# Optimization experiments

Hardware: AMD Instinct MI355X
Metric: run time of the kernel (lower is better)

The kernel has to match this reference:

```python
import jax, jax.numpy as jnp
from jax import lax

D_MODEL = 1024
BATCH = 8
SEQ = 4096
DEPTH = 2

GRID_W = 64
CTX_LEN = 256
N_EVEN = (DEPTH + 1) // 2
N_ODD = DEPTH // 2
RMS_EPS = 1e-6

HEAD_DIM = 64
CONV_CH = D_MODEL // 2
CONV_K = 3
ATT_Q_HEADS = (D_MODEL // 2) // HEAD_DIM
ATT_KV_HEADS = ATT_Q_HEADS // 4
ATT_GROUP = ATT_Q_HEADS // ATT_KV_HEADS
ATT_Q_DIM = ATT_Q_HEADS * HEAD_DIM
ATT_KV_DIM = ATT_KV_HEADS * HEAD_DIM
IN_SPLITS = (CONV_CH, 2 * CONV_CH, 3 * CONV_CH, 3 * CONV_CH + ATT_Q_DIM, 3 * CONV_CH + ATT_Q_DIM + ATT_KV_DIM)
IN_PROJ_DIM = 3 * CONV_CH + ATT_Q_DIM + 2 * ATT_KV_DIM
Q_BLOCK = 128
ATT_SCALE = HEAD_DIM ** -0.5
ROPE_THETA = 10000.0
ROPE_AXIS_DIM = HEAD_DIM // 2

RWKV_HEAD = 64
RWKV_HEADS = D_MODEL // RWKV_HEAD
DECAY_LORA = 64
ICLR_LORA = 64
GATE_LORA = 128
GN_EPS = 64e-5
L2_EPS = 1e-12

PEER_HEADS = 8
PEER_NKEYS = 128
PEER_EXPERTS = PEER_NKEYS * PEER_NKEYS
PEER_TOPK = 16
PEER_QDIM = 256
PEER_HALF = PEER_QDIM // 2
PEER_CHUNK = 128


def rms_norm(x, gain):
    xf = x.astype(jnp.float32)
    y = xf * lax.rsqrt(jnp.mean(xf * xf, axis=-1, keepdims=True) + RMS_EPS)
    return (y * gain.astype(jnp.float32)).astype(x.dtype)


def modulate(x, shift, scale):
    return x * (1 + scale) + shift


def rope_2d_tables(seq_len):
    t = jnp.arange(seq_len, dtype=jnp.int32)
    row = (t // GRID_W).astype(jnp.float32)
    col = (t % GRID_W).astype(jnp.float32)
    inv_freq = ROPE_THETA ** (-jnp.arange(0, ROPE_AXIS_DIM, 2, dtype=jnp.float32) / ROPE_AXIS_DIM)
    ang = jnp.concatenate([row[:, None] * inv_freq, col[:, None] * inv_freq], axis=-1)
    return jnp.cos(ang), jnp.sin(ang)


def apply_rope(x, cos, sin):
    shp = x.shape
    xf = x.astype(jnp.float32).reshape(shp[:-1] + (shp[-1] // 2, 2))
    x1, x2 = xf[..., 0], xf[..., 1]
    bshape = (cos.shape[0],) + (1,) * (x.ndim - 3) + (cos.shape[1],)
    c, s = cos.reshape(bshape), sin.reshape(bshape)
    out = jnp.stack([x1 * c - x2 * s, x1 * s + x2 * c], axis=-1)
    return out.reshape(shp).astype(x.dtype)


def short_conv(x, w):
    T = x.shape[1]
    pad = CONV_K // 2
    xp = jnp.pad(x, ((0, 0), (pad, pad), (0, 0)))
    return sum(xp[:, j:j + T] * w[j] for j in range(CONV_K))


def block_attention(q, k, v):
    B, T = q.shape[:2]
    nb = T // Q_BLOCK
    qb = jnp.moveaxis(q.reshape(B, nb, Q_BLOCK, ATT_KV_HEADS, ATT_GROUP, HEAD_DIM), 1, 0)

    def one_block(qblk):
        s = jnp.einsum('bqkgd,bskd->bkgqs', qblk, k, preferred_element_type=jnp.float32) * ATT_SCALE
        p = jax.nn.softmax(s, axis=-1).astype(v.dtype)
        return jnp.einsum('bkgqs,bskd->bqkgd', p, v)

    out = lax.map(one_block, qb)
    return jnp.moveaxis(out, 0, 1).reshape(B, T, ATT_Q_DIM)


def conv_attn_mixer(xn_c, xn_l, w_in, conv_w, q_gain, k_gain, w_out, rope_cos, rope_sin, need_ctx_out):
    B, S, _ = xn_l.shape
    L = xn_c.shape[1]
    h_l, gb_l, gc_l, q_l, k_l, v_l = jnp.split(xn_l @ w_in, IN_SPLITS, axis=-1)
    h_c, gb_c, gc_c, q_c, k_c, v_c = jnp.split(xn_c @ w_in, IN_SPLITS, axis=-1)
    k_l = apply_rope(rms_norm(k_l.reshape(B, S, ATT_KV_HEADS, HEAD_DIM), k_gain), rope_cos, rope_sin)
    k_c = rms_norm(k_c.reshape(B, L, ATT_KV_HEADS, HEAD_DIM), k_gain)
    v_l = v_l.reshape(B, S, ATT_KV_HEADS, HEAD_DIM)
    v_c = v_c.reshape(B, L, ATT_KV_HEADS, HEAD_DIM)
    q_l = apply_rope(rms_norm(q_l.reshape(B, S, ATT_Q_HEADS, HEAD_DIM), q_gain), rope_cos, rope_sin)
    att_l = block_attention(q_l.reshape(B, S, ATT_KV_HEADS, ATT_GROUP, HEAD_DIM),
                            jnp.concatenate([k_c, k_l], axis=1), jnp.concatenate([v_c, v_l], axis=1))
    conv_l = gb_l * short_conv(gc_l * h_l, conv_w)
    y_l = jnp.concatenate([conv_l, att_l], axis=-1) @ w_out
    y_c = None
    if need_ctx_out:
        q_c = rms_norm(q_c.reshape(B, L, ATT_Q_HEADS, HEAD_DIM), q_gain)
        att_c = block_attention(q_c.reshape(B, L, ATT_KV_HEADS, ATT_GROUP, HEAD_DIM), k_c, v_c)
        conv_c = gb_c * short_conv(gc_c * h_c, conv_w)
        y_c = jnp.concatenate([conv_c, att_c], axis=-1) @ w_out
    return y_l, y_c


def shift_latent(x):
    B, S, D = x.shape
    rows = S // GRID_W
    q = D // 4
    g = x.reshape(B, rows, GRID_W, D)
    left = jnp.pad(g[:, :, :-1, 0:q], ((0, 0), (0, 0), (1, 0), (0, 0)))
    right = jnp.pad(g[:, :, 1:, q:2 * q], ((0, 0), (0, 0), (0, 1), (0, 0)))
    up = jnp.pad(g[:, :-1, :, 2 * q:3 * q], ((0, 0), (1, 0), (0, 0), (0, 0)))
    down = jnp.pad(g[:, 1:, :, 3 * q:], ((0, 0), (0, 1), (0, 0), (0, 0)))
    return jnp.concatenate([left, right, up, down], axis=-1).reshape(B, S, D)


def shift_context(x):
    h = x.shape[-1] // 2
    prev = jnp.pad(x[:, :-1, :h], ((0, 0), (1, 0), (0, 0)))
    nxt = jnp.pad(x[:, 1:, h:], ((0, 0), (0, 1), (0, 0)))
    return jnp.concatenate([prev, nxt], axis=-1)


def _heads(t):
    return t.reshape(t.shape[0], t.shape[1], RWKV_HEADS, RWKV_HEAD)


def rwkv_project(xn, shifted, mu, w_r, w_k, w_v, g1, g2, k_k, k_a, w0, w1, w2, a0, a1, a2):
    f32 = jnp.float32
    xx = shifted - xn
    xr, xw, xk, xv, xa, xg = [xn + xx * mu[m] for m in range(6)]
    r = xr @ w_r
    k = xk @ w_k
    v = xv @ w_v
    g = jax.nn.sigmoid(xg @ g1) @ g2
    kk = _heads((k * k_k).astype(f32))
    kk = kk * lax.rsqrt(jnp.sum(kk * kk, axis=-1, keepdims=True) + L2_EPS)
    per_dir = []
    for d in range(2):
        logw = -jax.nn.softplus(-(w0[d] + jnp.tanh(xw @ w1[d]) @ w2[d]).astype(f32)) - 0.5
        decay = jnp.exp(-jnp.exp(logw))
        a = jax.nn.sigmoid((a0[d] + (xa @ a1[d]) @ a2[d]).astype(f32))
        kd = k.astype(f32) * (1 + (a - 1) * k_a)
        per_dir.append((_heads(decay), _heads(a), _heads(kd)))
    return _heads(r.astype(f32)), _heads(v.astype(f32)), g, kk, per_dir


def wkv_scan(r, decay, k, v, kk, a, state0, reverse, need_out):
    tm = lambda t: jnp.swapaxes(t, 0, 1)

    def step(S, inp):
        r_t, w_t, k_t, v_t, kk_t, a_t = inp
        sa = jnp.einsum('bhij,bhj->bhi', S, -kk_t)
        S = S * w_t[:, :, None, :] + sa[..., :, None] * (kk_t * a_t)[..., None, :] + v_t[..., :, None] * k_t[..., None, :]
        y = jnp.einsum('bhij,bhj->bhi', S, r_t) if need_out else None
        return S, y

    s_fin, ys = lax.scan(step, state0, (tm(r), tm(decay), tm(k), tm(v), tm(kk), tm(a)), reverse=reverse)
    return s_fin, (tm(ys) if need_out else None)


def rwkv7_bidir(xn_c, xn_l, mu, w_r, w_k, w_v, w_o, g1, g2, k_k, k_a, r_k, w0, w1, w2, a0, a1, a2, gn_w, gn_b, need_ctx_out):
    r_c, v_c, g_c, kk_c, dirs_c = rwkv_project(xn_c, shift_context(xn_c), mu, w_r, w_k, w_v, g1, g2, k_k, k_a, w0, w1, w2, a0, a1, a2)
    r_l, v_l, g_l, kk_l, dirs_l = rwkv_project(xn_l, shift_latent(xn_l), mu, w_r, w_k, w_v, g1, g2, k_k, k_a, w0, w1, w2, a0, a1, a2)
    B = xn_l.shape[0]
    state0 = jnp.zeros((B, RWKV_HEADS, RWKV_HEAD, RWKV_HEAD), jnp.float32)
    ys_l, ys_c = [], []
    for d, rev in enumerate((False, True)):
        dec_c, a_c, kd_c = dirs_c[d]
        s_ctx, y_cd = wkv_scan(r_c, dec_c, kd_c, v_c, kk_c, a_c, state0, rev, need_ctx_out)
        dec_l, a_l, kd_l = dirs_l[d]
        _, y_ld = wkv_scan(r_l, dec_l, kd_l, v_l, kk_l, a_l, s_ctx, rev, True)
        ys_l.append(y_ld)
        ys_c.append(y_cd)

    def readout(y_sum, r, v, g, k_sum):
        Bq, Tq = y_sum.shape[:2]
        mean = jnp.mean(y_sum, axis=-1, keepdims=True)
        var = jnp.mean(jnp.square(y_sum - mean), axis=-1, keepdims=True)
        yn = ((y_sum - mean) * lax.rsqrt(var + GN_EPS)).reshape(Bq, Tq, D_MODEL) * gn_w + gn_b
        bonus = (jnp.sum(r * k_sum * r_k, axis=-1, keepdims=True) * v).reshape(Bq, Tq, D_MODEL)
        return ((yn + bonus).astype(g.dtype) * g) @ w_o

    y_l = readout(ys_l[0] + ys_l[1], r_l, v_l, g_l, dirs_l[0][2] + dirs_l[1][2])
    y_c = None
    if need_ctx_out:
        y_c = readout(ys_c[0] + ys_c[1], r_c, v_c, g_c, dirs_c[0][2] + dirs_c[1][2])
    return y_l, y_c


def peer_ffn(xn, w_q, sub_keys, u_tab, v_tab):
    B, T, D = xn.shape
    chunks = xn.reshape(-1, PEER_CHUNK, D)

    def chunk_fn(xc):
        n = xc.shape[0]
        q = (xc @ w_q).reshape(n, PEER_HEADS, 2, PEER_HALF)
        s = jnp.einsum('nhpd,hpkd->nhpk', q, sub_keys, preferred_element_type=jnp.float32)
        s1, i1 = lax.top_k(s[:, :, 0], PEER_TOPK)
        s2, i2 = lax.top_k(s[:, :, 1], PEER_TOPK)
        cand_s = (s1[..., :, None] + s2[..., None, :]).reshape(n, PEER_HEADS, PEER_TOPK * PEER_TOPK)
        cand_i = (i1[..., :, None] * PEER_NKEYS + i2[..., None, :]).reshape(n, PEER_HEADS, PEER_TOPK * PEER_TOPK)
        top_s, pos = lax.top_k(cand_s, PEER_TOPK)
        idx = jnp.take_along_axis(cand_i, pos, axis=-1)
        gate = jax.nn.softmax(top_s, axis=-1)
        u = u_tab[idx]
        v = v_tab[idx]
        act = jax.nn.gelu(jnp.einsum('nd,nhkd->nhk', xc, u, preferred_element_type=jnp.float32), approximate=False)
        return jnp.einsum('nhk,nhkd->nd', (gate * act).astype(v.dtype), v)

    return lax.map(chunk_fn, chunks).reshape(B, T, D)


def setup_inputs(seed: int = 0) -> dict:
    key = jax.random.key(seed)
    ks = list(jax.random.split(key, 40))
    it = iter(ks)
    D = D_MODEL

    def nrm(shape, scale):
        return scale * jax.random.normal(next(it), shape, jnp.float32)

    inp = {}
    inp['x'] = nrm((BATCH, SEQ, D), 1.0)
    inp['c'] = nrm((BATCH, D), 1.0)
# ... rest of the reference not shown
```

## Files before the change

### kernel.hip

```cpp
#include <hip/hip_runtime.h>
#include <hip/hip_cooperative_groups.h>
#include <cstdio>
namespace cg = cooperative_groups;

#ifndef N_LAUNCH_MODE
#define N_LAUNCH_MODE 0
#endif

typedef unsigned short u16;
typedef unsigned char u8;
typedef __attribute__((ext_vector_type(8))) short bf16x8;
typedef __attribute__((ext_vector_type(16))) float f32x16;

#define NT 512
#define TTOK 34816
#define NLAT 32768
#define DM 1024
#define LDSS 72
#define LDS_BYTES 149504
#define NPHASE 22
#ifndef REPEAT_MASK
#define REPEAT_MASK 0
#endif
#ifndef PHASE_MASK
// ... 910 lines not shown
__device__ __forceinline__ void phase_peer_act(const P& p, const u16* XN2, const char* tab, const int* IDX, const float* GATE, float* COEF, int ntok, char* lds) {
  const int tid = tid_(), lane = tid & 63, wave = tid >> 6;
  int* le = (int*)(lds + wave * 1536);
  float* lg = (float*)(le + 128);
  int* ls = le + 256;
  const int part = blockIdx.x & 7;
  const int wv = (blockIdx.x >> 3) * 8 + wave, nwv = (gridDim.x >> 3) * 8;
  const float* SU = (const float*)(tab + TAB_SU);
  const float* SV = (const float*)(tab + TAB_SV);
  const int q = lane >> 4;
  const bool hi = (lane & 32) != 0, b4 = (lane & 16) != 0;
  int i0 = 0, i1 = 0; float g0 = 0.f, g1 = 0.f; uint4 x0 = make_uint4(0, 0, 0, 0), x1 = x0;
  if (wv < ntok) {
    i0 = IDX[(size_t)wv * 128 + lane]; i1 = IDX[(size_t)wv * 128 + 64 + lane];
    g0 = GATE[(size_t)wv * 128 + lane]; g1 = GATE[(size_t)wv * 128 + 64 + lane];
    const u16* xr = XN2 + (size_t)wv * DM + lane * 16;
    x0 = *(const uint4*)xr; x1 = *(const uint4*)(xr + 8);
  }
  for (int tok = wv; tok < ntok; tok += nwv) {
    int ni0 = 0, ni1 = 0; float ng0 = 0.f, ng1 = 0.f; uint4 nx0 = make_uint4(0, 0, 0, 0), nx1 = nx0;
    const int nt = tok + nwv;
    if (nt < ntok) {
      ni0 = IDX[(size_t)nt * 128 + lane]; ni1 = IDX[(size_t)nt * 128 + 64 + lane];
      ng0 = GATE[(size_t)nt * 128 + lane]; ng1 = GATE[(size_t)nt * 128 + 64 + lane];
      const u16* xr = XN2 + (size_t)nt * DM + lane * 16;
      nx0 = *(const uint4*)xr; nx1 = *(const uint4*)(xr + 8);
    }
    const bool s0 = (i0 >> 11) == part, s1 = (i1 >> 11) == part;
    const unsigned long long m0 = __ballot(s0), m1 = __ballot(s1);
    const int c0 = __popcll(m0), cnt = c0 + __popcll(m1);
    const int p0 = __builtin_amdgcn_mbcnt_hi((unsigned)(m0 >> 32), __builtin_amdgcn_mbcnt_lo((unsigned)m0, 0));
    const int p1 = c0 + __builtin_amdgcn_mbcnt_hi((unsigned)(m1 >> 32), __builtin_amdgcn_mbcnt_lo((unsigned)m1, 0));
    if (s0) { le[p0] = i0; lg[p0] = g0; ls[p0] = lane; }
    if (s1) { le[p1] = i1; lg[p1] = g1; ls[p1] = 64 + lane; }
    const int cntp = (cnt + 3) & ~3;
    if (lane < cntp - cnt) { le[cnt + lane] = part << 11; lg[cnt + lane] = 0.f; ls[cnt + lane] = -1; }
    const f2 xf0 = f2{bflo(x0.x), bfhi(x0.x)}, xf1 = f2{bflo(x0.y), bfhi(x0.y)}, xf2 = f2{bflo(x0.z), bfhi(x0.z)}, xf3 = f2{bflo(x0.w), bfhi(x0.w)};
    const f2 xf4 = f2{bflo(x1.x), bfhi(x1.x)}, xf5 = f2{bflo(x1.y), bfhi(x1.y)}, xf6 = f2{bflo(x1.z), bfhi(x1.z)}, xf7 = f2{bflo(x1.w), bfhi(x1.w)};
    for (int base = 0; base < cntp; base += 24) {
      uint4 w[24];
      const int evl = le[base + (lane < 24 ? lane : 0)];
#pragma unroll
      for (int gq = 0; gq < 6; ++gq) {
        if (base + 4 * gq < cntp) {
#pragma unroll
          for (int k = 0; k < 4; ++k) {
            int e = __builtin_amdgcn_readlane(evl, 4 * gq + k);
            w[4 * gq + k] = *(const uint4*)(tab + (size_t)e * 1024 + lane * 16);
          }
        } else {
#pragma unroll
          for (int k = 0; k < 4; ++k) w[4 * gq + k] = make_uint4(0, 0, 0, 0);
        }
      }
#pragma unroll
      for (int gq = 0; gq < 6; ++gq) {
        if (base + 4 * gq < cntp) {
          float d0 = DOT16(w[4 * gq]), d1 = DOT16(w[4 * gq + 1]), d2 = DOT16(w[4 * gq + 2]), d3 = DOT16(w[4 * gq + 3]);
          float kA = swapsum32(d0, d2), kB = swapsum32(d1, d3);
          float kC = swapsum16(kA, kB);
          kC = red16(kC);
          const int j = base + 4 * gq + q;
          const int e = le[j]; const float gt = lg[j]; const int slot = ls[j];
          float act = kC * SU[e];
          float coef = gt * 0.5f * act * (1.f + erff(act * 0.70710678118654752f)) * SV[e];
          if ((lane & 15) == 0 && slot >= 0) COEF[(size_t)tok * 128 + slot] = coef;
        }
      }
    }
    i0 = ni0; i1 = ni1; g0 = ng0; g1 = ng1; x0 = nx0; x1 = nx1;
  }
}

__device__ __forceinline__ void phase_peer_sum(const P& p, int layer, const char* tab, const int* IDX, const float* COEF, int ntok, float* dummy_dst) {
  const int tid = tid_(), lane = tid & 63, wave = tid >> 6;
  const int sl = blockIdx.x & 7;
  const int wv = (blockIdx.x >> 3) * 8 + wave, nwv = (gridDim.x >> 3) * 8;
  const int g = lane >> 3, ch = lane & 7;
  const char* V8 = tab + TAB_V8 + (size_t)sl * 16384 * 128 + ch * 16;
  const float* mod = (const float*)(p.ws + O_MOD) + (size_t)layer * 9 * 6144;
  float* HC = (float*)(p.ws + O_HC);
  const bool b5 = (lane & 32) != 0, b4 = (lane & 16) != 0, b3 = (lane & 8) != 0;
  const int c = sl * 128 + ch * 16 + (b5 ? 8 : 0) + (b4 ? 4 : 0) + (b3 ? 2 : 0);
  uint4 ia, ib, ic, id; float4 ca, cb, cc, cd;
  ia = ib = ic = id = make_uint4(0, 0, 0, 0); ca = cb = cc = cd = make_float4(0, 0, 0, 0);
  if (wv < ntok) {
    const int* ip = IDX + (size_t)wv * 128 + g * 16;
    const float* cp = COEF + (size_t)wv * 128 + g * 16;
    ia = *(const uint4*)ip; ib = *(const uint4*)(ip + 4); ic = *(const uint4*)(ip + 8); id = *(const uint4*)(ip + 12);
    ca = *(const float4*)cp; cb = *(const float4*)(cp + 4); cc = *(const float4*)(cp + 8); cd = *(const float4*)(cp + 12);
  }
  for (int tok = wv; tok < ntok; tok += nwv) {
    const unsigned ev[16] = {ia.x, ia.y, ia.z, ia.w, ib.x, ib.y, ib.z, ib.w, ic.x, ic.y, ic.z, ic.w, id.x, id.y, id.z, id.w};
    const float cv[16] = {ca.x, ca.y, ca.z, ca.w, cb.x, cb.y, cb.z, cb.w, cc.x, cc.y, cc.z, cc.w, cd.x, cd.y, cd.z, cd.w};
    uint4 w[16];
#pragma unroll
    for (int i = 0; i < 16; ++i) w[i] = *(const uint4*)(V8 + (size_t)ev[i] * 128);
    float* dst = (dummy_dst ? dummy_dst + (size_t)tok * DM : (tok < NLAT ? p.out + (size_t)tok * DM : HC + (size_t)(tok - NLAT) * DM)) + c;
    float2 o = *(float2*)dst;
    const int nt = tok + nwv;
    if (nt < ntok) {
      const int* ip = IDX + (size_t)nt * 128 + g * 16;
      const float* cp = COEF + (size_t)nt * 128 + g * 16;
      ia = *(const uint4*)ip; ib = *(const uint4*)(ip + 4); ic = *(const uint4*)(ip + 8); id = *(const uint4*)(ip + 12);
      ca = *(const float4*)cp; cb = *(const float4*)(cp + 4); cc = *(const float4*)(cp + 8); cd = *(const float4*)(cp + 12);
    }
    f2 acc[8];
#pragma unroll
    for (int k = 0; k < 8; ++k) acc[k] = f2{0.f, 0.f};
#pragma unroll
    for (int i = 0; i < 16; ++i) {
      f2 c2 = f2{cv[i], cv[i]};
      acc[0] = __builtin_elementwise_fma(dec8(w[i].x, false), c2, acc[0]); acc[1] = __builtin_elementwise_fma(dec8(w[i].x, true), c2, acc[1]);
      acc[2] = __builtin_elementwise_fma(dec8(w[i].y, false), c2, acc[2]); acc[3] = __builtin_elementwise_fma(dec8(w[i].y, true), c2, acc[3]);
      acc[4] = __builtin_elementwise_fma(dec8(w[i].z, false), c2, acc[4]); acc[5] = __builtin_elementwise_fma(dec8(w[i].z, true), c2, acc[5]);
      acc[6] = __builtin_elementwise_fma(dec8(w[i].w, false), c2, acc[6]); acc[7] = __builtin_elementwise_fma(dec8(w[i].w, true), c2, acc[7]);
    }
    float r8[8];
#pragma unroll
    for (int k = 0; k < 4; ++k) {
      r8[2 * k] = swapsum32(acc[k].x, acc[4 + k].x);
      r8[2 * k + 1] = swapsum32(acc[k].y, acc[4 + k].y);
    }
    float r4[4];
#pragma unroll
    for (int k = 0; k < 4; ++k) r4[k] = swapsum16(r8[k], r8[4 + k]);
    float r2[2];
#pragma unroll
    for (int k = 0; k < 2; ++k) {
      float kx = b3 ? r4[2 + k] : r4[k], sx = b3 ? r4[k] : r4[2 + k];
      r2[k] = kx + dppf<0x128>(sx);
    }
    const int mi = tok < NLAT ? (tok >> 12) : 8;
    const float2 mv = *(const float2*)(mod + mi * 6144 + 5 * 1024 + c);
    o.x += mv.x * r2[0]; o.y += mv.y * r2[1];
    *(float2*)dst = o;
  }
}

__device__ __forceinline__ void phase_scan(const P& p, char* lds, bool dummy) {
  float* buf = (float*)lds;
  float* vbuf = (float*)(lds + 81920);
  u16* ybuf = (u16*)(lds + 81920 + 16384);
  const int tid = tid_(), lane = tid & 63, wave = tid >> 6;
  const int c = lane & 7, irow = wave * 8 + (lane >> 3);
  const u16* R = (const u16*)(p.ws + O_R);
  const u16* Kp = (const u16*)(p.ws + O_K);
  const u16* Vp = (const u16*)(p.ws + O_V);
  const int ps = tid >> 4, col4 = (tid & 15) * 4;
  for (int item = blockIdx.x; item < 256; item += gridDim.x) {
    const int dir = item & 1, hh = (item >> 1) & 15, b = item >> 5;
    char* WA = p.ws + (dir ? O_WA1 : O_WA0);
    float* BON = (float*)(p.ws + O_BONUS) + (size_t)dir * NLAT * 16;
    float kkc[4], kac[4], rkc[4];
#pragma unroll
    for (int e = 0; e < 4; ++e) {
      kkc[e] = p.in[20][hh * 64 + col4 + e];
      kac[e] = p.in[21][hh * 64 + col4 + e];
      rkc[e] = p.in[22][hh * 64 + col4 + e];
    }
    auto rowof = [&](int s) -> int {
      if (s < 256) { int pos = dir ? 255 - s : s; return NLAT + b * 256 + pos; }
      int u = s - 256; int pos = dir ? 4095 - u : u; return b * 4096 + pos;
    };
    uint2 pr, pk, pv; unsigned pw, pa; int prow;
    auto gload = [&](int ch) {
      prow = rowof(ch * 32 + ps);
      size_t o = (size_t)prow * 1024 + hh * 64 + col4;
      pr = *(const uint2*)(R + o); pk = *(const uint2*)(Kp + o); pv = *(const uint2*)(Vp + o);
      const char* wp = WA + (size_t)prow * 2048 + hh * 128;
      pw = *(const unsigned*)(wp + col4); pa = *(const unsigned*)(wp + 64 + col4);
    };
    auto prep = [&](int bi) {
      float rr[4] = {bflo(pr.x), bfhi(pr.x), bflo(pr.y), bfhi(pr.y)};
      float kq[4] = {bflo(pk.x), bfhi(pk.x), bflo(pk.y), bfhi(pk.y)};
      float4 vv = make_float4(bflo(pv.x), bfhi(pv.x), bflo(pv.y), bfhi(pv.y));
      float w[4], a[4], kr[4], kk[4], bb[4], kd[4];
      float ss = 0.f;
#pragma unroll
      for (int e = 0; e < 4; ++e) {
        w[e] = 0.5f + (float)((pw >> (8 * e)) & 255u) * (1.f / 510.f);
        a[e] = (float)((pa >> (8 * e)) & 255u) * (1.f / 255.f);
        kr[e] = kq[e] * kkc[e];
        ss += kr[e] * kr[e];
      }
      ss = red16(ss);
      float inv = rsqrtf(ss + 1e-12f);
      float bn = 0.f;
#pragma unroll
      for (int e = 0; e < 4; ++e) {
        kk[e] = kr[e] * inv;
        bb[e] = kk[e] * a[e];
        kd[e] = kq[e] * (1.f + (a[e] - 1.f) * kac[e]);
        bn += rr[e] * kd[e] * rkc[e];
      }
      bn = red16(bn);
      if ((tid & 15) == 0 && prow < NLAT) BON[(size_t)prow * 16 + hh] = bn;
      float* d = buf + bi * 10240 + ((ps * 8 + (col4 >> 3)) * 5) * 8 + (col4 & 7);
      *(float4*)(d) = make_float4(rr[0], rr[1], rr[2], rr[3]);
      *(float4*)(d + 8) = make_float4(w[0], w[1], w[2], w[3]);
      *(float4*)(d + 16) = make_float4(kk[0], kk[1], kk[2], kk[3]);
      *(float4*)(d + 24) = make_float4(bb[0], bb[1], bb[2], bb[3]);
      *(float4*)(d + 32) = make_float4(kd[0], kd[1], kd[2], kd[3]);
      *(float4*)(vbuf + bi * 2048 + ps * 64 + col4) = vv;
    };
    float S[8];
#pragma unroll
    for (int j = 0; j < 8; ++j) S[j] = 0.f;
    gload(0);
    prep(0);
    __syncthreads();
    for (int ch = 0; ch < 136; ++ch) {
      const int cur = ch & 1;
      if (ch + 1 < 136) gload(ch + 1);
      const float* bq = buf + cur * 10240 + c * 40;
      const float* vq = vbuf + cur * 2048 + irow;
      float4 nr0, nr1, nw0, nw1, nk0, nk1, nb0, nb1, nd0, nd1; float nvi;
      {
        const float* q = bq;
        nr0 = *(const float4*)(q); nr1 = *(const float4*)(q + 4); nw0 = *(const float4*)(q + 8); nw1 = *(const float4*)(q + 12);
        nk0 = *(const float4*)(q + 16); nk1 = *(const float4*)(q + 20); nb0 = *(const float4*)(q + 24); nb1 = *(const float4*)(q + 28);
        nd0 = *(const float4*)(q + 32); nd1 = *(const float4*)(q + 36); nvi = vq[0];
      }
#pragma unroll 4
      for (int t = 0; t < 32; ++t) {
        const float4 r0 = nr0, r1 = nr1, w0 = nw0, w1 = nw1, k0 = nk0, k1 = nk1, b0 = nb0, b1 = nb1, d0 = nd0, d1 = nd1;
        const float vi = nvi;
        if (t + 1 < 32) {
          const float* q = bq + (t + 1) * 320;
          nr0 = *(const float4*)(q); nr1 = *(const float4*)(q + 4); nw0 = *(const float4*)(q + 8); nw1 = *(const float4*)(q + 12);
          nk0 = *(const float4*)(q + 16); nk1 = *(const float4*)(q + 20); nb0 = *(const float4*)(q + 24); nb1 = *(const float4*)(q + 28);
          nd0 = *(const float4*)(q + 32); nd1 = *(const float4*)(q + 36); nvi = vq[(t + 1) * 64];
        }
        float sa = (S[0] * k0.x + S[1] * k0.y) + (S[2] * k0.z + S[3] * k0.w) + ((S[4] * k1.x + S[5] * k1.y) + (S[6] * k1.z + S[7] * k1.w));
        sa = red8(sa);
        S[0] = fmaf(S[0], w0.x, fmaf(-sa, b0.x, vi * d0.x));
        S[1] = fmaf(S[1], w0.y, fmaf(-sa, b0.y, vi * d0.y));
        S[2] = fmaf(S[2], w0.z, fmaf(-sa, b0.z, vi * d0.z));
        S[3] = fmaf(S[3], w0.w, fmaf(-sa, b0.w, vi * d0.w));
        S[4] = fmaf(S[4], w1.x, fmaf(-sa, b1.x, vi * d1.x));
        S[5] = fmaf(S[5], w1.y, fmaf(-sa, b1.y, vi * d1.y));
        S[6] = fmaf(S[6], w1.z, fmaf(-sa, b1.z, vi * d1.z));
        S[7] = fmaf(S[7], w1.w, fmaf(-sa, b1.w, vi * d1.w));
        float y = (S[0] * r0.x + S[1] * r0.y) + (S[2] * r0.z + S[3] * r0.w) + ((S[4] * r1.x + S[5] * r1.y) + (S[6] * r1.z + S[7] * r1.w));
        y = red8(y);
        if (c == 0) ybuf[t * 64 + irow] = f2bf(y);
      }
      __syncthreads();
      if (ch >= 8 && !dummy) {
        int row = rowof(ch * 32 + ps);
        uint2 yv = *(const uint2*)(ybuf + ps * 64 + col4);
        *(uint2*)(WA + (size_t)row * 2048 + hh * 128 + col4 * 2) = yv;
      }
      if (ch + 1 < 136) prep(cur ^ 1);
      __syncthreads();
    }
  }
}

__device__ __forceinline__ void phase_readout(const P& p) {
  const u16* Vp = (const u16*)(p.ws + O_V);
  const u16* G = (const u16*)(p.ws + O_G);
  u16* Z = (u16*)(p.ws + O_Z);
  const float* BON = (const float*)(p.ws + O_BONUS);
  const size_t gt = (size_t)blockIdx.x * NT + tid_(), gn = (size_t)gridDim.x * NT;
  for (size_t it = gt; it < (size_t)NLAT * 16 * 8; it += gn) {
    int sub = (int)(it & 7); size_t grp = it >> 3;
    int hh = (int)(grp & 15); int row = (int)(grp >> 4);
    uint4 y0 = *(const uint4*)(p.ws + O_WA0 + (size_t)row * 2048 + hh * 128 + sub * 16);
    uint4 y1 = *(const uint4*)(p.ws + O_WA1 + (size_t)row * 2048 + hh * 128 + sub * 16);
    float y[8] = {bflo(y0.x) + bflo(y1.x), bfhi(y0.x) + bfhi(y1.x), bflo(y0.y) + bflo(y1.y), bfhi(y0.y) + bfhi(y1.y),
                  bflo(y0.z) + bflo(y1.z), bfhi(y0.z) + bfhi(y1.z), bflo(y0.w) + bflo(y1.w), bfhi(y0.w) + bfhi(y1.w)};
    float s = 0.f;
#pragma unroll
    for (int e = 0; e < 8; ++e) s += y[e];
    float mean = red8(s) * (1.f / 64.f);
    float vs = 0.f;
#pragma unroll
    for (int e = 0; e < 8; ++e) { y[e] -= mean; vs += y[e] * y[e]; }
    float var = red8(vs) * (1.f / 64.f);
    float rs = rsqrtf(var + 64e-5f);
    float bonus = BON[(size_t)row * 16 + hh] + BON[(size_t)NLAT * 16 + (size_t)row * 16 + hh];
    int col = hh * 64 + sub * 8;
    uint4 vv = *(const uint4*)(Vp + (size_t)row * DM + col);
    uint4 gg = *(const uint4*)(G + (size_t)row * DM + col);
    float vf[8] = {bflo(vv.x), bfhi(vv.x), bflo(vv.y), bfhi(vv.y), bflo(vv.z), bfhi(vv.z), bflo(vv.w), bfhi(vv.w)};
    float gf[8] = {bflo(gg.x), bfhi(gg.x), bflo(gg.y), bfhi(gg.y), bflo(gg.z), bfhi(gg.z), bflo(gg.w), bfhi(gg.w)};
    float z[8];
#pragma unroll
    for (int e = 0; e < 8; ++e) z[e] = (y[e] * rs * p.in[29][col + e] + p.in[30][col + e] + bonus * vf[e]) * gf[e];
    uint4 ov; ov.x = pack2(z[0], z[1]); ov.y = pack2(z[2], z[3]); ov.z = pack2(z[4], z[5]); ov.w = pack2(z[6], z[7]);
    *(uint4*)(Z + (size_t)row * DM + col) = ov;
  }
}

__device__ __forceinline__ bool xcd_tile(int k, int Tm, int Tn, int& mt, int& nt) {
  const int x = blockIdx.x & 7, j = blockIdx.x >> 3, J = gridDim.x >> 3;
  const int u = j + J * k;
  if (u >= (Tm >> 3) * Tn) return false;
  mt = (u / Tn) * 8 + x; nt = u % Tn;
  return true;
}

__device__ __forceinline__ void grid_barrier(unsigned* bar, unsigned target) {
#if defined(__HIP_DEVICE_COMPILE__)
  asm volatile("s_waitcnt vmcnt(0)" ::: "memory");
  __syncthreads();
  if (tid_() == 0) {
    __builtin_amdgcn_fence(__ATOMIC_RELEASE, "agent");
    __hip_atomic_fetch_add(bar, 1u, __ATOMIC_RELAXED, __HIP_MEMORY_SCOPE_AGENT);
    while (__hip_atomic_load(bar, __ATOMIC_RELAXED, __HIP_MEMORY_SCOPE_AGENT) < target) __builtin_amdgcn_s_sleep(1);
    __builtin_amdgcn_fence(__ATOMIC_ACQUIRE, "agent");
  }
  __syncthreads();
#endif
}

__global__ void __launch_bounds__(NT) fwd_kernel(P p) {
  extern __shared__ __attribute__((aligned(16))) char lds[];
  cg::grid_group grid = cg::this_grid();
  char* ws = p.ws;
  const float* mod0 = (const float*)(ws + O_MOD);
  const float* mod1 = mod0 + 9 * 6144;
  unsigned epoch = 0;
  for (int ph = p.ph_lo; ph < p.ph_hi; ++ph) {
    if (ph > p.ph_lo) {
      if (ph == p.ph_lo + 1) grid.sync();
      else { ++epoch; grid_barrier((unsigned*)(p.ws + O_BAR), epoch * gridDim.x); }
    }
    if (!((PHASE_MASK >> ph) & 1)) continue;
    const int nrep = ((REPEAT_MASK >> ph) & 1) ? 2 : 1;
    for (int rep = 0; rep < nrep; ++rep) {
    const bool dummy = rep + 1 < nrep;
    if (rep) grid.sync();
    switch (ph) {
      case 0: phase_prep(p, lds); break;
      case 1: phase_norm(p, p.in[0], p.in[2], p.in[6], 0, 0, TTOK, (u16*)(ws + O_XN)); break;
      case 2: {
        u16* hgg = (u16*)(ws + O_HGG); u16* Q = (u16*)(ws + O_Q); u16* KBp = (u16*)(ws + O_KB); u16* VT = (u16*)(ws + O_VT);
        for (int kq = 0, mt = 0, ntw = 0; xcd_tile(kq, 136, 10, mt, ntw); ++kq) {
          if (ntw < 8) {
            const int n0w = ntw * 256;
            u16* dbase; int dld;
            if (n0w < 1536) { dbase = hgg + n0w; dld = 1536; } else { dbase = Q + (n0w - 1536); dld = 512; }
            auto xf = [&](float v, int row, int col) -> float { return v; };
            auto dstf = [&](int row) -> u16* { return dbase + (size_t)row * dld; };
            gemm_tile256<false>((const u16*)(ws + O_XN), 1024, nullptr, (const u16*)(ws + O_WIN) + (size_t)n0w * 1024, 1024, 1024,
                                mt * 256, xf, dstf, (u16*)lds);
            continue;
          }
          int nt = 8 + ntw;
          int n0 = nt * 128;
          auto epi = [&](int row, int col, float v0, float v1, float v2, float v3) {
            int n = n0 + col;
            float v[4] = {v0, v1, v2, v3};
            if (n < 1536) {
#pragma unroll
              for (int j = 0; j < 4; ++j) hgg[(size_t)(row + j) * 1536 + n] = f2bf(v[j]);
            } else if (n < 2048) {
#pragma unroll
              for (int j = 0; j < 4; ++j) Q[(size_t)(row + j) * 512 + n - 1536] = f2bf(v[j]);
            } else if (n < 2176) {
#pragma unroll
              for (int j = 0; j < 4; ++j) KBp[(size_t)(row + j) * 128 + n - 2048] = f2bf(v[j]);
            } else {
              int kvh = (n - 2176) >> 6, d = (n - 2176) & 63;
              int b, pos;
              if (row < NLAT) { b = row >> 12; pos = 256 + (row & 4095); } else { b = (row - NLAT) >> 8; pos = (row - NLAT) & 255; }
              uint2 o; o.x = pack2(v0, v1); o.y = pack2(v2, v3);
              *(uint2*)(VT + ((size_t)((b * 2 + kvh) * 64 + d)) * 4352 + pos) = o;
            }
          };
          if (nt < 17) {
            u16* dbase; int dld;
            if (n0 < 1536) { dbase = hgg + n0; dld = 1536; } else if (n0 < 2048) { dbase = Q + (n0 - 1536); dld = 512; } else { dbase = KBp + (n0 - 2048); dld = 128; }
            auto xf = [&](float v, int row, int col) -> float { return v; };
            auto dstf = [&](int row) -> u16* { return dbase + (size_t)row * dld; };
            gemm_tile<false, 1>((const u16*)(ws + O_XN), 1024, nullptr, (const u16*)(ws + O_WIN) + (size_t)n0 * 1024, 1024, 1024,
                                mt * 256, xf, dstf, (u16*)lds);
          } else {
            gemm_tile<false, 0>((const u16*)(ws + O_XN), 1024, nullptr, (const u16*)(ws + O_WIN) + (size_t)n0 * 1024, 1024, 1024,
                                mt * 256, epi, 0, (u16*)lds);
          }
        }
      } break;
      case 3: phase_conv_qk(p); break;
      case 4: phase_attn(p, lds); break;
      case 5: {
        float* HC = (float*)(ws + O_HC);
        for (int kq = 0, mt = 0, nt = 0; xcd_tile(kq, 136, 8, mt, nt); ++kq) {
          int n0 = nt * 128;
          auto epi = [&](int row, int col, float v0, float v1, float v2, float v3) {
            int n = n0 + col;
            float v[4] = {v0, v1, v2, v3};
#pragma unroll
            for (int j = 0; j < 4; ++j) {
              int rw = row + j;
              if (rw < NLAT) {
                float g = mod0[(rw >> 12) * 6144 + 2048 + n];
                p.out[(size_t)rw * DM + n] = p.in[0][(size_t)rw * DM + n] + g * v[j];
              } else {
                float g = mod0[8 * 6144 + 2048 + n];
                HC[(size_t)(rw - NLAT) * DM + n] = p.in[2][(size_t)(rw - NLAT) * DM + n] + g * v[j];
              }
            }
          };
          gemm_tile<false, 0>((const u16*)(ws + O_XN), 1024, nullptr, (const u16*)(ws + O_WOUT) + (size_t)n0 * 1024, 1024, 1024,
                              mt * 256, epi, 0, (u16*)lds);
        }
      } break;
      case 6: phase_norm(p, p.out, (const float*)(ws + O_HC), p.in[7], 0, 3, TTOK, (u16*)(ws + O_XN)); break;
      case 7: case 18: {
        int layer = ph == 7 ? 0 : 1;
        int mtiles = layer == 0 ? 136 : 128;
        u16* PQ = (u16*)(ws + (layer == 0 ? O_PQ0 : O_PQ1));
        const u16* Wq = (const u16*)(ws + O_WQ) + (size_t)layer * 2048 * 1024;
        for (int kq = 0, mt = 0, nt = 0; xcd_tile(kq, mtiles, 8, mt, nt); ++kq) {
          int n0 = nt * 256;
          auto epi = [&](int row, int col, float v0, float v1, float v2, float v3) {
            int n = n0 + col;
            float v[4] = {v0, v1, v2, v3};
#pragma unroll
            for (int j = 0; j < 4; ++j) PQ[(size_t)(row + j) * 2048 + n] = f2bf(v[j]);
          };
          auto xf = [&](float v, int row, int col) -> float { return v; };
          auto dstf = [&](int row) -> u16* { return PQ + (size_t)row * 2048 + n0; };
          gemm_tile256<false>((const u16*)(ws + O_XN), 1024, nullptr, Wq + (size_t)n0 * 1024, 1024, 1024, mt * 256, xf, dstf, (u16*)lds);
        }
      } break;
      case 8: phase_peer_topk(p, 0, (const u16*)(ws + O_PQ0), TTOK, (int*)(ws + O_IDX0), (float*)(ws + O_GATE0), lds); break;
      case 9: phase_peer_act(p, (const u16*)(ws + O_XN), ws + O_TAB0, (const int*)(ws + O_IDX0), (const float*)(ws + O_GATE0),
                             (float*)(ws + O_COEF0), TTOK, lds); break;
      case 10: phase_peer_sum(p, 0, ws + O_TAB0, (const int*)(ws + O_IDX0), (const float*)(ws + O_COEF0), TTOK, dummy ? (float*)(ws + O_A2R) : nullptr); break;
      case 11: phase_norm(p, p.out, (const float*)(ws + O_HC), p.in[6] + 1024, 1, 0, TTOK, (u16*)(ws + O_XN)); break;
      case 12: {
        u16* LORA = (u16*)(ws + O_LORA);
        for (int kq = 0;; ++kq) {
          const int u = (blockIdx.x >> 3) + (gridDim.x >> 3) * kq;
          if (u >= 17 * 27) break;
          int mt, nt;
          if (u < 408) { int g = u / 136, rem = u % 136; mt = (rem >> 3) * 8 + (blockIdx.x & 7); nt = g * 8 + (rem & 7); }
          else { int v2 = u - 408; mt = (v2 / 3) * 8 + (blockIdx.x & 7); nt = 24 + v2 % 3; }
          const u16* Bp; int mixi; u16* dstp = nullptr; int kind;
          if (nt < 8) { Bp = (const u16*)(ws + O_WR) + (size_t)nt * 128 * 1024; mixi = 0; dstp = (u16*)(ws + O_R) + nt * 128; kind = 0; }
          else if (nt < 16) { Bp = (const u16*)(ws + O_WK) + (size_t)(nt - 8) * 128 * 1024; mixi = 2; dstp = (u16*)(ws + O_K) + (nt - 8) * 128; kind = 0; }
          else if (nt < 24) { Bp = (const u16*)(ws + O_WV) + (size_t)(nt - 16) * 128 * 1024; mixi = 3; dstp = (u16*)(ws + O_V) + (nt - 16) * 128; kind = 0; }
          else if (nt == 24) { Bp = (const u16*)(ws + O_W1); mixi = 1; kind = 1; }
          else if (nt == 25) { Bp = (const u16*)(ws + O_A1); mixi = 4; kind = 2; }
          else { Bp = (const u16*)(ws + O_G1); mixi = 5; kind = 3; }
          auto epi = [&](int row, int col, float v0, float v1, float v2, float v3) {
            float v[4] = {v0, v1, v2, v3};
            if (kind == 0) {
#pragma unroll
              for (int j = 0; j < 4; ++j) dstp[(size_t)(row + j) * 1024 + col] = f2bf(v[j]);
            } else if (kind == 1) {
#pragma unroll
              for (int j = 0; j < 4; ++j) LORA[(size_t)(row + j) * 384 + col] = f2bf(tanhf(v[j]));
            } else if (kind == 2) {
#pragma unroll
              for (int j = 0; j < 4; ++j) LORA[(size_t)(row + j) * 384 + 128 + col] = f2bf(v[j]);
            } else {
#pragma unroll
              for (int j = 0; j < 4; ++j) LORA[(size_t)(row + j) * 384 + 256 + col] = f2bf(sigmoidf_(v[j]));
            }
          };
          auto xf = [&](float v, int row, int col) -> float { return kind == 1 ? tanhf(v) : (kind == 3 ? sigmoidf_(v) : v); };
          u16* dbase = kind == 0 ? dstp : (LORA + (kind - 1) * 128);
          const int dld = kind == 0 ? 1024 : 384;
          auto dstf = [&](int row) -> u16* { return dbase + (size_t)row * dld; };
          gemm_tile<true, 1>((const u16*)(ws + O_XN), 1024, p.in[13] + mixi * 1024, Bp, 1024, 1024, mt * 256, xf, dstf, (u16*)lds);
        }
      } break;
      case 13: {
        const u16* LORA = (const u16*)(ws + O_LORA);
        u16* G = (u16*)(ws + O_G);
        for (int t = blockIdx.x; t < 136 * 40; t += gridDim.x) {
          int mt = t / 40, nt = t % 40;
          int grp = nt >> 3, n0 = (nt & 7) * 128;
          const u16* Ap; const u16* Bp; int K, ldb;
          if (grp < 2) { Ap = LORA + grp * 64; Bp = (const u16*)(ws + O_W2) + (size_t)grp * 65536 + (size_t)n0 * 64; K = 64; ldb = 64; }
          else if (grp < 4) { Ap = LORA + 128 + (grp - 2) * 64; Bp = (const u16*)(ws + O_A2) + (size_t)(grp - 2) * 65536 + (size_t)n0 * 64; K = 64; ldb = 64; }
          else { Ap = LORA + 256; Bp = (const u16*)(ws + O_G2) + (size_t)n0 * 128; K = 128; ldb = 128; }
          int d = grp & 1;
          u8* WA = (u8*)(ws + (d ? O_WA1 : O_WA0));
          auto epi = [&](int row, int col, float v0, float v1, float v2, float v3) {
            int n = n0 + col;
            float v[4] = {v0, v1, v2, v3};
            if (grp < 2) {
              float w0 = p.in[23][d * 1024 + n];
#pragma unroll
              for (int j = 0; j < 4; ++j) {
                float x = w0 + v[j];
                float dec = __expf(-0.6065306597126334f * sigmoidf_(x));
                float q = rintf((dec - 0.5f) * 510.f);
                q = fminf(fmaxf(q, 0.f), 255.f);
                WA[(size_t)(row + j) * 2048 + (n >> 6) * 128 + (n & 63)] = (u8)q;
              }
            } else if (grp < 4) {
              float a0 = p.in[26][d * 1024 + n];
#pragma unroll
              for (int j = 0; j < 4; ++j) {
                float a = sigmoidf_(a0 + v[j]);
                float q = fminf(fmaxf(rintf(a * 255.f), 0.f), 255.f);
                WA[(size_t)(row + j) * 2048 + (n >> 6) * 128 + 64 + (n & 63)] = (u8)q;
              }
            } else {
#pragma unroll
              for (int j = 0; j < 4; ++j) G[(size_t)(row + j) * 1024 + n] = f2bf(v[j]);
            }
          };
          if (grp < 4) {
            const float* b0p = (grp < 2 ? p.in[23] : p.in[26]) + d * 1024 + n0;
            auto q8 = [&](float v, int row, int col) -> unsigned {
              float x = b0p[col] + v;
              float qv;
              if (grp < 2) { float dec = __expf(-0.6065306597126334f * sigmoidf_(x)); qv = rintf((dec - 0.5f) * 510.f); }
              else { qv = rintf(sigmoidf_(x) * 255.f); }
              return (unsigned)fminf(fmaxf(qv, 0.f), 255.f);
            };
            auto dst8 = [&](int row, int c16) -> u8* {
              int n = n0 + c16 * 16;
              return WA + (size_t)row * 2048 + (n >> 6) * 128 + (grp < 2 ? 0 : 64) + (n & 63);
            };
            gemm_tile<false, 2>(Ap, 384, nullptr, Bp, ldb, K, mt * 256, q8, dst8, (u16*)lds);
          } else {
            auto xf = [&](float v, int row, int col) -> float { return v; };
            auto dstf = [&](int row) -> u16* { return G + (size_t)row * 1024 + n0; };
            gemm_tile<false, 1>(Ap, 384, nullptr, Bp, ldb, K, mt * 256, xf, dstf, (u16*)lds);
          }
        }
      } break;
      case 14: phase_scan(p, lds, dummy); break;
      case 15:
        phase_readout(p);
        convert_tab_fp8(p.in[33] + (size_t)16384 * 1024, p.in[34] + (size_t)16384 * 1024, ws + O_TAB1);
        break;
      case 16: {
        for (int kq = 0, mt = 0, nt = 0; xcd_tile(kq, 128, 8, mt, nt); ++kq) {
          int n0 = nt * 128;
          auto epi = [&](int row, int col, float v0, float v1, float v2, float v3) {
            int n = n0 + col;
            float v[4] = {v0, v1, v2, v3};
#pragma unroll
            for (int j = 0; j < 4; ++j) {
              int rw = row + j;
              float g = mod1[(rw >> 12) * 6144 + 2048 + n];
              p.out[(size_t)rw * DM + n] += g * v[j];
            }
          };
          gemm_tile<false, 0>((const u16*)(ws + O_Z), 1024, nullptr, (const u16*)(ws + O_WO) + (size_t)n0 * 1024, 1024, 1024,
                              mt * 256, epi, 0, (u16*)lds);
        }
      } break;
      case 17: phase_norm(p, p.out, nullptr, p.in[7] + 1024, 1, 3, NLAT, (u16*)(ws + O_XN)); break;
      case 19: phase_peer_topk(p, 1, (const u16*)(ws + O_PQ1), NLAT, (int*)(ws + O_IDX1), (float*)(ws + O_GATE1), lds); break;
      case 20: phase_peer_act(p, (const u16*)(ws + O_XN), ws + O_TAB1, (const int*)(ws + O_IDX1), (const float*)(ws + O_GATE1),
                              (float*)(ws + O_COEF1), NLAT, lds); break;
      case 21: phase_peer_sum(p, 1, ws + O_TAB1, (const int*)(ws + O_IDX1), (const float*)(ws + O_COEF1), NLAT, dummy ? (float*)(ws + O_A5R) : nullptr); break;
      default: break;
    }
    }
  }
}

extern "C" void kernel_launch(void* const* d_in, const int* in_sizes, int n_in, void* d_out, int out_size, void* d_ws,
                              size_t ws_size, hipStream_t stream) {
  static int grid = 0;
  if (grid == 0) {
    if (n_in != 35 || ws_size < WS_END) {
      fprintf(stderr, "kernel_launch: unexpected n_in %d or ws_size %zu (need %zu)\n", n_in, ws_size, (size_t)WS_END);
      grid = -1;
      return;
    }
    int dev = 0, cus = 0, per_cu = 0;
    hipGetDevice(&dev);
    hipDeviceGetAttribute(&cus, hipDeviceAttributeMultiprocessorCount, dev);
    hipFuncSetAttribute((const void*)fwd_kernel, hipFuncAttributeMaxDynamicSharedMemorySize, LDS_BYTES);
    hipOccupancyMaxActiveBlocksPerMultiprocessor(&per_cu, (const void*)fwd_kernel, NT, LDS_BYTES);
    (void)hipGetLastError();
    if (per_cu < 1) per_cu = 1;
    grid = (cus / 8) * 8;
    if (grid > cus * per_cu) grid = cus * per_cu;
  }
  if (grid < 0) return;
  P p{};
  for (int i = 0; i < 35; ++i) p.in[i] = (const float*)d_in[i];
  p.out = (float*)d_out;
  p.ws = (char*)d_ws;
#if N_LAUNCH_MODE == 0
  (void)hipMemsetAsync((char*)d_ws + O_BAR, 0, 256, stream);
  p.ph_lo = 0; p.ph_hi = NPHASE;
  void* args[] = {&p};
  hipError_t e = hipLaunchCooperativeKernel((const void*)fwd_kernel, dim3(grid), dim3(NT), args, LDS_BYTES, stream);
  if (e != hipSuccess) fprintf(stderr, "cooperative launch failed: %s (grid %d)\n", hipGetErrorString(e), grid);
#else
  for (int ph = 0; ph < NPHASE; ++ph) {
    p.ph_lo = ph; p.ph_hi = ph + 1;
    hipLaunchKernelGGL(fwd_kernel, dim3(grid), dim3(NT), LDS_BYTES, stream, p);
  }
#endif
}
```

Measured before the change: 6.842 ms.

## Replace flat global-atomic grid barrier with hierarchical per-XCD barrier

Swaps the single-counter grid barrier between phases for a two-level barrier. Blocks first arrive on a per-XCD counter, and only the last arriver of each XCD touches a top-level counter and generation word; the others spin on a per-XCD generation flag. The block count per XCD and the number of active XCDs are discovered once at kernel start and cached in the last 16 bytes of LDS. The goal is to cut contention on one atomic address across the whole grid. The cost is more atomics and spin paths, a spin timeout escape, a larger zeroed barrier region, and a risk that phase code overwrites the cached LDS words.

```diff
diff --git a/kernel.hip b/kernel.hip
--- a/kernel.hip
+++ b/kernel.hip
@@ -1236,15 +1236,66 @@
   return true;
 }
 
-__device__ __forceinline__ void grid_barrier(unsigned* bar, unsigned target) {
+#define XB_TMO      128
+#define XB_XCNT(j)  (256  + 64 * (j))
+#define XB_XSUB(j)  (1280 + 64 * (j))
+#define XB_XGEN(j)  (2304 + 64 * (j))
+#define XB_TOP      3328
+#define XB_TOPGEN   3392
+#define XCD_BAR_WORDS 3456
+#define XB_SPIN_CAP (1u << 18)
+#define LAS __attribute__((address_space(3)))
+__device__ __forceinline__ unsigned xb_ld(unsigned* p)              { return __hip_atomic_load(p, __ATOMIC_RELAXED, __HIP_MEMORY_SCOPE_AGENT); }
+__device__ __forceinline__ unsigned xb_add(unsigned* p, unsigned v) { return __hip_atomic_fetch_add(p, v, __ATOMIC_RELAXED, __HIP_MEMORY_SCOPE_AGENT); }
+__device__ __forceinline__ unsigned xb_xcc_id() { return (unsigned)__builtin_amdgcn_s_getreg((3 << 11) | 20) & 0xFu; }
+#define XB_SPIN(cond, bar) do { unsigned _sp = 0; while (cond) { __builtin_amdgcn_s_sleep(1); \
+    if ((++_sp & 255u) == 0u) { if (xb_ld(&(bar)[XB_TMO])) break; if (_sp > XB_SPIN_CAP) { atomicAdd(&(bar)[XB_TMO], 1u); break; } } } } while (0)
+struct XcdBarrier { unsigned* bar; unsigned x; volatile LAS unsigned* st; };
+__device__ __forceinline__ XcdBarrier xcd_barrier_post(unsigned* bar, volatile LAS unsigned* st) {
+  XcdBarrier b; b.bar = bar; b.x = xb_xcc_id(); b.st = st;
+  if (tid_() == 0) (void)xb_add(&bar[XB_XCNT(b.x)], 1u);
+  return b;
+}
+__device__ __forceinline__ void xcd_barrier_complete(unsigned* bar, unsigned x, unsigned& nloc, unsigned& nx) {
+  const unsigned G = gridDim.x * gridDim.y * gridDim.z;
+  unsigned sum, cnt, mine, sp = 0u;
+  for (;;) {
+    sum = 0u; cnt = 0u; mine = 0u;
+#pragma unroll
+    for (unsigned j = 0; j < 16; ++j) { const unsigned c = xb_ld(&bar[XB_XCNT(j)]); sum += c; cnt += (c > 0u) ? 1u : 0u; mine = (j == x) ? c : mine; }
+    if (sum == G) break;
+    __builtin_amdgcn_s_sleep(1);
+    if ((++sp & 255u) == 0u) { if (xb_ld(&bar[XB_TMO])) break; if (sp > XB_SPIN_CAP) { atomicAdd(&bar[XB_TMO], 1u); break; } }
+  }
+  nloc = mine > 0u ? mine : 1u; nx = cnt > 0u ? cnt : 1u;
+}
+__device__ __forceinline__ void xcd_barrier(char* wsb, char* ldsb) {
 #if defined(__HIP_DEVICE_COMPILE__)
+  XcdBarrier b; b.bar = (unsigned*)(wsb + O_BAR); b.x = xb_xcc_id(); b.st = (volatile LAS unsigned*)(ldsb + LDS_BYTES - 16);
   asm volatile("s_waitcnt vmcnt(0)" ::: "memory");
   __syncthreads();
   if (tid_() == 0) {
-    __builtin_amdgcn_fence(__ATOMIC_RELEASE, "agent");
-    __hip_atomic_fetch_add(bar, 1u, __ATOMIC_RELAXED, __HIP_MEMORY_SCOPE_AGENT);
-    while (__hip_atomic_load(bar, __ATOMIC_RELAXED, __HIP_MEMORY_SCOPE_AGENT) < target) __builtin_amdgcn_s_sleep(1);
-    __builtin_amdgcn_fence(__ATOMIC_ACQUIRE, "agent");
+    unsigned* bar = b.bar;
+    __builtin_amdgcn_s_waitcnt(0);
+    unsigned nloc = b.st[0], nx = b.st[1];
+    if (nloc == 0u) { xcd_barrier_complete(bar, b.x, nloc, nx); b.st[0] = nloc; b.st[1] = nx; }
+    const unsigned old = xb_add(&bar[XB_XSUB(b.x)], 1u);
+    const unsigned gen = old / nloc;
+    if (old + 1u == (gen + 1u) * nloc) {
+      __builtin_amdgcn_fence(__ATOMIC_RELEASE, "agent");
+      asm volatile("s_waitcnt vmcnt(0)" ::: "memory");
+      const unsigned og = xb_add(&bar[XB_TOP], 1u);
+      const unsigned tg = og / nx;
+      if (og + 1u == (tg + 1u) * nx) xb_add(&bar[XB_TOPGEN], 1u);
+      else XB_SPIN(xb_ld(&bar[XB_TOPGEN]) == tg, bar);
+      __builtin_amdgcn_fence(__ATOMIC_ACQUIRE, "agent");
+      xb_add(&bar[XB_XGEN(b.x)], 1u);
+      asm volatile("s_waitcnt vmcnt(0)" ::: "memory");
+    } else {
+      XB_SPIN(xb_ld(&bar[XB_XGEN(b.x)]) == gen, bar);
+      __builtin_amdgcn_fence(__ATOMIC_ACQUIRE, "agent");
+      asm volatile("s_waitcnt vmcnt(0)" ::: "memory");
+    }
   }
   __syncthreads();
 #endif
@@ -1256,11 +1307,14 @@
   char* ws = p.ws;
   const float* mod0 = (const float*)(ws + O_MOD);
   const float* mod1 = mod0 + 9 * 6144;
-  unsigned epoch = 0;
+  volatile LAS unsigned* xst = (volatile LAS unsigned*)(lds + LDS_BYTES - 16);
+  if (tid_() == 0) { xst[0] = 0u; xst[1] = 0u; }
+  __syncthreads();
+  (void)xcd_barrier_post((unsigned*)(p.ws + O_BAR), xst);
   for (int ph = p.ph_lo; ph < p.ph_hi; ++ph) {
     if (ph > p.ph_lo) {
       if (ph == p.ph_lo + 1) grid.sync();
-      else { ++epoch; grid_barrier((unsigned*)(p.ws + O_BAR), epoch * gridDim.x); }
+      else xcd_barrier(p.ws, lds);
     }
     if (!((PHASE_MASK >> ph) & 1)) continue;
     const int nrep = ((REPEAT_MASK >> ph) & 1) ? 2 : 1;
@@ -1522,7 +1576,7 @@
   p.out = (float*)d_out;
   p.ws = (char*)d_ws;
 #if N_LAUNCH_MODE == 0
-  (void)hipMemsetAsync((char*)d_ws + O_BAR, 0, 256, stream);
+  (void)hipMemsetAsync((char*)d_ws + O_BAR, 0, 16384, stream);
   p.ph_lo = 0; p.ph_hi = NPHASE;
   void* args[] = {&p};
   hipError_t e = hipLaunchCooperativeKernel((const void*)fwd_kernel, dim3(grid), dim3(NT), args, LDS_BYTES, stream);
```

New measurement: 6.729 ms. About the same (-1.7%).
